# Performance work log

Hardware: AMD Instinct MI355X
Metric: run time of the kernel (lower is better)

Reference implementation:

```python
"""Hybrid YOCO-style decoder trunk: multi-scale pooling layers followed by
sliding-window GQA layers with attention sinks that share one K/V.

Inputs:
  x          (BATCH, SEQ, D_MODEL) float32 residual stream
  positions  (BATCH, SEQ) int32 token positions (used for rotary)
  parameters as built in setup_inputs()
Output:
  (BATCH, SEQ, D_MODEL) residual stream after DEPTH layers

Layers 0..N_A-1 : x += PostNorm(PoolMixer(PreNorm(x)));  x += PostNorm(ConvGLU(PreNorm(x)))
Shared K/V      : computed once from the stream after layer N_A-1 (incl. its FFN)
Layers N_A..    : x += PostNorm(SWA_sinks(Wq PreNorm(x), shared K, V));  x += PostNorm(ConvGLU(PreNorm(x)))
"""
import math
import jax, jax.numpy as jnp
from jax import lax

D_MODEL = 1024
BATCH = 8
SEQ = 4096
DEPTH = 4

N_A = DEPTH // 2
N_B = DEPTH - N_A
POOL_WINDOWS = (2, 4, 8, 16)
N_POOL_GROUPS = len(POOL_WINDOWS)
GROUP_CH = D_MODEL // N_POOL_GROUPS
HEAD_DIM = 64
N_Q_HEADS = D_MODEL // HEAD_DIM
N_KV_HEADS = 4
Q_PER_KV = N_Q_HEADS // N_KV_HEADS
WINDOW = 128
BLOCK = 128
ROPE_THETA = 10000.0
ATTN_SCALE = 1.0 / math.sqrt(HEAD_DIM)
NEG_INF = -1e30
D_FF = 2816
CONV_WIDTH = 3
RMS_EPS = 1e-6


def rms_norm(x, g):
    xf = x.astype(jnp.float32)
    y = xf * lax.rsqrt(jnp.mean(xf * xf, axis=-1, keepdims=True) + RMS_EPS)
    return (y * g.astype(jnp.float32)).astype(x.dtype)


def pool_mixer(h, w_pool, scale):
    """Per channel group: causal trailing mean over window w (count excludes padding) minus token,
    then per-group linear map and per-channel scale. h: (B,S,D)."""
    B, S, D = h.shape
    hf = h.astype(jnp.float32)
    csum = jnp.concatenate([jnp.zeros((B, 1, D), jnp.float32), jnp.cumsum(hf, axis=1)], axis=1)
    t = jnp.arange(1, S + 1)
    diffs = []
    for gi, w in enumerate(POOL_WINDOWS):
        sl = slice(gi * GROUP_CH, (gi + 1) * GROUP_CH)
        lo = jnp.maximum(t - w, 0)
        cnt = jnp.minimum(t, w).astype(jnp.float32)
        mean = (csum[:, 1:, sl] - csum[:, lo, sl]) / cnt[None, :, None]
        diffs.append(mean - hf[..., sl])
    d = jnp.stack(diffs, axis=2).astype(h.dtype)
    y = jnp.einsum('bsgc,gcd->bsgd', d, w_pool).reshape(B, S, D)
    return y * scale


def conv_glu_ffn(h, w_in, conv_w, conv_b, w_out):
    """Up-projection -> causal depthwise conv (width 3) -> GeGLU -> down-projection."""
    S = h.shape[1]
    u = h @ w_in
    up = jnp.pad(u, ((0, 0), (CONV_WIDTH - 1, 0), (0, 0)))
    u = sum(conv_w[k] * up[:, k:k + S] for k in range(CONV_WIDTH)) + conv_b
    gate, val = jnp.split(u, 2, axis=-1)
    return (jax.nn.gelu(gate, approximate=True) * val) @ w_out


def rope(x, cos, sin):
    """x: (B,S,H,Dh); cos/sin: (B,S,1,Dh/2). Half-split rotation over the full head dim."""
    xf = x.astype(jnp.float32)
    x1, x2 = jnp.split(xf, 2, axis=-1)
    return jnp.concatenate([x1 * cos - x2 * sin, x2 * cos + x1 * sin], axis=-1).astype(x.dtype)


def rope_tables(positions):
    inv_freq = 1.0 / (ROPE_THETA ** (jnp.arange(0, HEAD_DIM, 2, dtype=jnp.float32) / HEAD_DIM))
    ang = positions.astype(jnp.float32)[..., None] * inv_freq
    return jnp.cos(ang)[:, :, None, :], jnp.sin(ang)[:, :, None, :]


def band_blocks(t):
    """(B,S,Hkv,Dh) -> (B,nb,2*BLOCK,Hkv,Dh): previous block concatenated with own block."""
    B, S = t.shape[:2]
    nb = S // BLOCK
    tb = t.reshape(B, nb, BLOCK, N_KV_HEADS, HEAD_DIM)
    prev = jnp.pad(tb, ((0, 0), (1, 0), (0, 0), (0, 0), (0, 0)))[:, :-1]
    return jnp.concatenate([prev, tb], axis=2).astype(jnp.float32)


def swa_sink_attention(q, kk, vv, sinks):
    """q: (B,S,Hq,Dh) rotated; kk/vv: banded shared keys/values (B,nb,2*BLOCK,Hkv,Dh);
    sinks: (Hq,) per-head sink logits. Causal window of WINDOW keys (t-WINDOW < s <= t)."""
    B, S = q.shape[:2]
    nb = S // BLOCK
    qb = q.reshape(B, nb, BLOCK, N_KV_HEADS, Q_PER_KV, HEAD_DIM).astype(jnp.float32) * ATTN_SCALE
    s = jnp.einsum('bnqhgd,bnkhd->bnhgqk', qb, kk)
    qi = jnp.arange(BLOCK)[:, None]
    kj = jnp.arange(2 * BLOCK)[None, :]
    rel = BLOCK + qi - kj
    blk = jnp.arange(nb)[:, None, None]
    valid = (rel >= 0) & (rel < WINDOW) & (blk * BLOCK + kj - BLOCK >= 0)
    s = jnp.where(valid[None, :, None, None], s, NEG_INF)
    sink = sinks.astype(jnp.float32).reshape(N_KV_HEADS, Q_PER_KV)[None, None, :, :, None, None]
    m = jnp.maximum(jnp.max(s, axis=-1, keepdims=True), sink)
    p = jnp.exp(s - m)
    denom = jnp.sum(p, axis=-1) + jnp.exp(sink - m)[..., 0]
    o = jnp.einsum('bnhgqk,bnkhd->bnhgqd', p, vv) / denom[..., None]
    o = o.transpose(0, 1, 4, 2, 3, 5).reshape(B, S, N_Q_HEADS * HEAD_DIM)
    return o.astype(q.dtype)


def setup_inputs(seed: int = 0) -> dict:
    key = jax.random.key(seed)
    ks = jax.random.split(key, 20)
    f32 = jnp.float32
    D, F = D_MODEL, D_FF
    HQD, HKVD = N_Q_HEADS * HEAD_DIM, N_KV_HEADS * HEAD_DIM

    def gain(k, shape):
        return 1.0 + 0.05 * jax.random.normal(k, shape, f32)

    x = jax.random.normal(ks[0], (BATCH, SEQ, D), f32)
    positions = jnp.broadcast_to(jnp.arange(SEQ, dtype=jnp.int32)[None, :], (BATCH, SEQ))
    return {
        "x": x,
        "positions": positions,
        "mix_pre_g": gain(ks[1], (DEPTH, D)),
        "mix_post_g": gain(ks[2], (DEPTH, D)),
        "pool_w": jax.random.normal(ks[3], (N_A, N_POOL_GROUPS, GROUP_CH, GROUP_CH), f32) * GROUP_CH ** -0.5,
        "pool_scale": 1.0 + 0.1 * jax.random.normal(ks[4], (N_A, D), f32),
        "kv_norm_g": gain(ks[5], (D,)),
        "w_kv": jax.random.normal(ks[6], (D, 2 * HKVD), f32) * D ** -0.5,
        "w_q": jax.random.normal(ks[7], (N_B, D, HQD), f32) * D ** -0.5,
        "w_o": jax.random.normal(ks[8], (N_B, HQD, D), f32) * HQD ** -0.5,
        "sinks": jax.random.normal(ks[9], (N_B, N_Q_HEADS), f32),
        "ffn_pre_g": gain(ks[10], (DEPTH, D)),
        "ffn_post_g": gain(ks[11], (DEPTH, D)),
        "ffn_w_in": jax.random.normal(ks[12], (DEPTH, D, 2 * F), f32) * D ** -0.5,
        "ffn_conv_w": jax.random.normal(ks[13], (DEPTH, CONV_WIDTH, 2 * F), f32) * CONV_WIDTH ** -0.5,
        "ffn_conv_b": 0.01 * jax.random.normal(ks[14], (DEPTH, 2 * F), f32),
        "ffn_w_out": jax.random.normal(ks[15], (DEPTH, F, D), f32) * F ** -0.5,
    }


def reference(x, positions, mix_pre_g, mix_post_g, pool_w, pool_scale, kv_norm_g, w_kv,
              w_q, w_o, sinks, ffn_pre_g, ffn_post_g, ffn_w_in, ffn_conv_w, ffn_conv_b, ffn_w_out):
    B, S, D = x.shape
    cos, sin = rope_tables(positions)
    kk = vv = None
    for layer in range(DEPTH):
        h = rms_norm(x, mix_pre_g[layer])
        if layer < N_A:
            m = pool_mixer(h, pool_w[layer], pool_scale[layer])
        else:
            if layer == N_A:
                hkv = rms_norm(x, kv_norm_g)
                kv = (hkv @ w_kv).reshape(B, S, 2, N_KV_HEADS, HEAD_DIM)
                k_shared = rope(kv[:, :, 0], cos, sin)
                kk, vv = band_blocks(k_shared), band_blocks(kv[:, :, 1])
            j = layer - N_A
            q = rope((h @ w_q[j]).reshape(B, S, N_Q_HEADS, HEAD_DIM), cos, sin)
            m = swa_sink_attention(q, kk, vv, sinks[j]) @ w_o[j]
        x = x + rms_norm(m, mix_post_g[layer])
        f = conv_glu_ffn(rms_norm(x, ffn_pre_g[layer]), ffn_w_in[layer], ffn_conv_w[layer],
                         ffn_conv_b[layer], ffn_w_out[layer])
        x = x + rms_norm(f, ffn_post_g[layer])
    return x
```

## Files before the change

### kernel.hip

```cpp
#include <hip/hip_runtime.h>
#include <hip/hip_cooperative_groups.h>
#include <cstdio>
#include <cstdint>
#include <cmath>
namespace cg = cooperative_groups;

#define LAS __attribute__((address_space(3)))
#define PG8_LAS LAS
typedef unsigned short bf16_t;
typedef short bf16x8 __attribute__((ext_vector_type(8)));
typedef float f32x4 __attribute__((ext_vector_type(4)));
typedef float f32x16 __attribute__((ext_vector_type(16)));
typedef unsigned u32x4 __attribute__((ext_vector_type(4)));
typedef unsigned u32x2 __attribute__((ext_vector_type(2)));
typedef float f32x2_t __attribute__((ext_vector_type(2)));
typedef __bf16 bf16x2_t __attribute__((ext_vector_type(2)));

constexpr int D = 1024, BATCH = 8, SEQ = 4096, M = BATCH * SEQ, DEPTH = 4, NA = 2, FF = 2816, FF2 = 5632;
constexpr int HD = 64, NQH = 16, NKVH = 4, NQKV = 1536;
constexpr float RMS_EPS = 1e-6f;
constexpr float LOG2E = 1.4426950408889634f;

__device__ __forceinline__ unsigned pk2(float lo, float hi) { f32x2_t v = {lo, hi}; bf16x2_t b = __builtin_convertvector(v, bf16x2_t); return __builtin_bit_cast(unsigned, b); }
typedef _Float16 h16x2 __attribute__((ext_vector_type(2)));
// ... 11 lines not shown
    const float t = x * (c1 + c2 * x * x);
    const float e = __builtin_amdgcn_exp2f(t);
    return x * __builtin_amdgcn_rcpf(1.0f + e);
}

__device__ __forceinline__ float rs_from_slots(const float* slots, int row) {
    const f32x4 v = *(const f32x4*)(slots + (size_t)row * 4);
    return 1.0f / sqrtf(((v[0] + v[1]) + (v[2] + v[3])) * (1.0f / 1024.0f) + RMS_EPS);
}
namespace pg8 {
constexpr int BM = 256, BK = 64, HALF = 128, HTB = HALF * BK * 2  , STAGE_BYTES = 8 * HTB, NXCD = 8, WGM = 8;
__host__ __device__ __forceinline__ int lds_byte(int r, int c) { const int st = (r >> 4) * 2 + (c >> 5), rr = r & 15, cc = c & 31, ob = rr * 64 + cc * 2; return st * 1024 + (ob ^ (((ob >> 9) & 1) << 5)); }
__host__ __device__ __forceinline__ void stage_rc(int b, int& R, int& C) { const int st = b / 1024, sb = b % 1024, swz = sb ^ (((sb >> 9) & 1) << 5); R = (st >> 1) * 16 + swz / 64; C = (st & 1) * 32 + (swz % 64) / 2; }
__host__ __device__ __forceinline__ int perm32(int rho) { const int n = rho >> 4, i = rho & 15; return 8 * (i >> 2) + 4 * n + (i & 3); }

struct Unit { int pm, pn; };
struct Gemm { const bf16_t* A; const bf16_t* Bt; int lda, ldb, K, acol; };

struct StaticOrder {
    int nM, nN, nwg, G, c;
    __host__ __device__ void init(int M_, int N_, int G_, int c_) { nM = M_ / BM; nN = N_ / BM; nwg = nM * nN; G = G_; c = c_; }
    __host__ __device__ bool next(int i, Unit& u) const {
        const long L = (long)i * G + c; if (L >= nwg) return false;
        int wgid = (int)L; { const int q = nwg / NXCD, r = nwg % NXCD, xcd = wgid % NXCD, off = wgid / NXCD; wgid = (xcd < r ? xcd * (q + 1) : r * (q + 1) + (xcd - r) * q) + off; }
        const int nig = WGM * nN, gid = wgid / nig, fm = gid * WGM, gsz = (nM - fm) < WGM ? (nM - fm) : WGM;
        u.pm = fm + ((wgid % nig) % gsz); u.pn = (wgid % nig) / gsz; return true;
    }
    __device__ __forceinline__ void a_ready(const Unit&) const {}
    __device__ __forceinline__ void done(const Unit&) const {}
};
// ... 31 lines not shown
                __builtin_amdgcn_s_sleep(1);
            }
            __builtin_amdgcn_fence(__ATOMIC_ACQUIRE, "agent");
        }
        asm volatile("s_waitcnt vmcnt(0) lgkmcnt(0)" ::: "memory"); __builtin_amdgcn_s_barrier(); asm volatile("" ::: "memory");
        if (lane < 32) {
            const float* slot = xbuf + (size_t)(u.pm * BM + row) * 4; float q = 0.f;
#pragma unroll
            for (int t = 0; t < 4; ++t) q += __hip_atomic_load(slot + t, __ATOMIC_RELAXED, __HIP_MEMORY_SCOPE_AGENT);
            S[row] = 1.0f / sqrtf(q * (1.0f / 1024.0f) + RMS_EPS);
        }
        asm volatile("s_waitcnt lgkmcnt(0)" ::: "memory"); __builtin_amdgcn_s_barrier(); asm volatile("" ::: "memory");
    }
};
struct EpiResNorm {
    static constexpr bool PERM = false, AFTER_DRAIN = false, APERM = false;
    static __device__ __forceinline__ void partial(const f32x4 (&v)[2][2][4][2], const Unit& u, int wr, int wc, int fr, int fq, LAS unsigned char* xl, int wid, int lane, float* slots) {
        LAS float* P = (LAS float*)xl;
#pragma unroll
        for (int ai = 0; ai < 2; ++ai)
#pragma unroll
            for (int m = 0; m < 4; ++m) {
                float q = 0.f;
#pragma unroll
                for (int bj = 0; bj < 2; ++bj)
#pragma unroll
                    for (int n = 0; n < 2; ++n) { const f32x4 d = v[ai][bj][m][n]; q += (d[0] * d[0] + d[1] * d[1]) + (d[2] * d[2] + d[3] * d[3]); }
                q += __shfl_xor(q, 16); q += __shfl_xor(q, 32);
                if (fq == 0) P[(ai * HALF + wr * 64 + m * 16 + fr) * 4 + wc] = q;
            }
        asm volatile("s_waitcnt lgkmcnt(0)" ::: "memory"); __builtin_amdgcn_s_barrier(); asm volatile("" ::: "memory");
// ... 18 lines not shown
            for (int n = 0; n < 2; ++n) gv[bj][n] = *(const f32x4*)(g + col0 + bj * HALF + n * 16);
        st1.run(acc, u, wr, wc, fr, fq, xl, wid, lane);
#pragma unroll
        for (int ai = 0; ai < 2; ++ai)
#pragma unroll
            for (int m = 0; m < 4; ++m) { const int r = ai * HALF + wr * 64 + m * 16 + fr; const float sr = S[r]; const unsigned off = (unsigned)(u.pm * BM + r) * D + col0;
#pragma unroll
                for (int bj = 0; bj < 2; ++bj)
#pragma unroll
                    for (int n = 0; n < 2; ++n) { const u32x2 p = pre[ai][m][bj][n];
                        const f32x4 x1 = (f32x4){h_lo(p.x), h_hi(p.x), h_lo(p.y), h_hi(p.y)} + acc[ai][bj][m][n] * sr * gv[bj][n]; acc[ai][bj][m][n] = x1;
                        if (dst16) { u32x2 w; w.x = pkh2(x1[0], x1[1]); w.y = pkh2(x1[2], x1[3]); *(u32x2*)((unsigned short*)xdst + off + bj * HALF + n * 16) = w; }
                        else *(f32x4*)((float*)xdst + off + bj * HALF + n * 16) = x1; }
                asm volatile("" : "+v"(acc[ai][0][m][0]), "+v"(acc[ai][0][m][1]), "+v"(acc[ai][1][m][0]), "+v"(acc[ai][1][m][1])); }
        if (xn) {
#pragma unroll
            for (int ai = 0; ai < 2; ++ai)
#pragma unroll
                for (int m = 0; m < 4; ++m) { const int r = ai * HALF + wr * 64 + m * 16 + fr; const unsigned off = (unsigned)(u.pm * BM + r) * D + col0;
#pragma unroll
                    for (int bj = 0; bj < 2; ++bj)
#pragma unroll
                        for (int n = 0; n < 2; ++n) { const f32x4 x1 = acc[ai][bj][m][n]; u32x2 w; w.x = pk2(x1[0], x1[1]); w.y = pk2(x1[2], x1[3]); *(u32x2*)(xn + off + bj * HALF + n * 16) = w; } }
            partial(acc, u, wr, wc, fr, fq, xl, wid, lane, st2.xbuf);
        }
    }
};

struct EpiQKV {
    static constexpr bool PERM = true, AFTER_DRAIN = false, APERM = false;
    bf16_t* Q; bf16_t* Kb; bf16_t* Vt; const float* cs; const float* sn; const LAS float* rsl; int pm8;
    __device__ __forceinline__ void operator()(f32x4 (&acc)[2][2][4][2], const Unit& u, int wr, int wc, int fr, int fq, LAS unsigned char*) const {
#pragma unroll
        for (int ai = 0; ai < 2; ++ai)
#pragma unroll
            for (int m = 0; m < 4; ++m) { const float rs = rsl[((u.pm >> 3) - pm8) * 256 + ai * HALF + wr * 64 + m * 16 + fr];
#pragma unroll
                for (int bj = 0; bj < 2; ++bj)
#pragma unroll
                    for (int n = 0; n < 2; ++n) acc[ai][bj][m][n] = acc[ai][bj][m][n] * rs; }
        if (u.pn <= 4) {
            bf16_t* base; int ld, head;
            if (u.pn < 4) { base = Q; ld = D; head = u.pn * 4 + wc; } else { base = Kb; ld = 256; head = wc; }
#pragma unroll
            for (int ai = 0; ai < 2; ++ai)
// ... 24 lines not shown
#pragma unroll
                    for (int bj = 0; bj < 2; ++bj)
#pragma unroll
                        for (int n = 0; n < 2; ++n)
#pragma unroll
                            for (int e = 0; e < 4; ++e) {
                                const int c = bj * HALF + wc * 32 + 8 * fq + 4 * n + e, hk = c >> 6, d = c & 63;
                                Vt[((size_t)((b * NKVH + hk) * HD + d)) * SEQ + s] = (bf16_t)(pk2(acc[ai][bj][m][n][e], 0.f) & 0xffffu);
                            }
                }
        }
    }
};

struct EpiGlu {
    static constexpr bool PERM = true, AFTER_DRAIN = false, APERM = true;
    bf16_t* Aout; const float* cw; const float* cb; float* side; const LAS float* rsl; int pm8;
    __device__ __forceinline__ void operator()(f32x4 (&acc)[2][2][4][2], const Unit& u, int wr, int wc, int fr, int fq, LAS unsigned char* xl) const {
        LAS f32x4* X = (LAS f32x4*)xl;
        const int tc0 = wc * 32 + 8 * fq;
        f32x4 W[2][8];
#define GLU_LOADW(n) do { const int c0 = u.pn * 128 + tc0 + 4 * (n); \
            W[n][0] = *(const f32x4*)(cw + c0); W[n][1] = *(const f32x4*)(cw + FF2 + c0); W[n][2] = *(const f32x4*)(cw + 2 * FF2 + c0); W[n][3] = *(const f32x4*)(cb + c0); \
            W[n][4] = *(const f32x4*)(cw + FF + c0); W[n][5] = *(const f32x4*)(cw + FF2 + FF + c0); W[n][6] = *(const f32x4*)(cw + 2 * FF2 + FF + c0); W[n][7] = *(const f32x4*)(cb + FF + c0); } while (0)
        GLU_LOADW(0);
#pragma unroll
        for (int ai = 0; ai < 2; ++ai)
#pragma unroll
            for (int m = 0; m < 4; ++m) { const float rs = rsl[((u.pm >> 3) - pm8) * 256 + ai * HALF + wr * 64 + 4 * fr + m];
#pragma unroll
                for (int bj = 0; bj < 2; ++bj)
// ... 71 lines not shown
    for (int i = 0; i < 2; ++i) { int R, C; stage_rc(tid * 16 + i * 8192, R, C); const int Rb = Epi::PERM ? ((R & ~31) + perm32(R & 31)) : R;
        const int Ra = Epi::APERM ? ((R & 64) + 4 * (R & 15) + ((R >> 4) & 3)) : R;
        voffA[i] = (unsigned)(Ra * g.lda + C) * 2u; voffB[i] = (unsigned)(Rb * g.ldb + C) * 2u; }
    const size_t kstep = (size_t)(BK * 2);
    const size_t hstepA = (size_t)HALF * g.lda * 2, hstepB = (size_t)HALF * g.ldb * 2;
    const size_t tstepA = 2 * hstepA, tstepB = 2 * hstepB;
    const unsigned ldsw = (unsigned)wid * 1024u;
    const int aoff = lds_byte(wr * 64 + fr, fq * 8), boff = lds_byte(wc * 32 + fr, fq * 8);
#define PG8_SA(b, h) (((b) * 2 + (h)) * HTB)
#define PG8_SB(b, h) ((4 + (b) * 2 + (h)) * HTB)
#define PG8_STAGE(bufoff, gbase, voff) do { _Pragma("unroll") for (int _i = 0; _i < 2; ++_i) \
        __builtin_amdgcn_global_load_lds((const unsigned*)((const char*)(gbase) + (voff)[_i]), (PG8_LAS unsigned*)(lds + (bufoff) + ldsw + _i * 8192), 16, 0, 0); } while (0)
#define PG8_LDA(dst, b, h) do { _Pragma("unroll") for (int m = 0; m < 4; ++m) _Pragma("unroll") for (int k = 0; k < 2; ++k) dst[m][k] = *(const PG8_LAS bf16x8*)(lds + PG8_SA(b, h) + aoff + m * 2048 + k * 1024); } while (0)
#define PG8_LDB(dst, b, h) do { _Pragma("unroll") for (int n = 0; n < 2; ++n) _Pragma("unroll") for (int k = 0; k < 2; ++k) dst[n][k] = *(const PG8_LAS bf16x8*)(lds + PG8_SB(b, h) + boff + n * 2048 + k * 1024); } while (0)
#define PG8_MMA(ai, bj, At, Bt) do { __builtin_amdgcn_s_setprio(1); _Pragma("unroll") for (int m = 0; m < 4; ++m) _Pragma("unroll") for (int n = 0; n < 2; ++n) _Pragma("unroll") for (int k = 0; k < 2; ++k) \
        acc[ai][bj][m][n] = __builtin_amdgcn_mfma_f32_16x16x32_bf16(Bt[n][k], At[m][k], acc[ai][bj][m][n], 0, 0, 0); __builtin_amdgcn_s_setprio(0); } while (0)
#define PG8_WAIT_V(n) asm volatile("s_waitcnt vmcnt(" #n ")" ::: "memory")
#define PG8_WAIT_L(n) asm volatile("s_waitcnt lgkmcnt(" #n ")" ::: "memory")
#define PG8_BAR __builtin_amdgcn_s_barrier()
#define PG8_SCHED __builtin_amdgcn_sched_barrier(0)
    Unit cur, nxt; int ui = 0;
    if (!S.next(0, cur)) return;
    f32x4 acc[2][2][4][2];
#pragma unroll
    for (int a = 0; a < 2; ++a)
#pragma unroll
        for (int b = 0; b < 2; ++b)
#pragma unroll
            for (int m = 0; m < 4; ++m)
#pragma unroll
                for (int n = 0; n < 2; ++n) acc[a][b][m][n] = (f32x4){0.f, 0.f, 0.f, 0.f};
// ... 104 lines not shown
struct Args {
    const float* x; const int* positions; const float* mix_pre_g; const float* mix_post_g; const float* pool_w; const float* pool_scale;
    const float* kv_norm_g; const float* w_kv; const float* w_q; const float* w_o; const float* sinks; const float* ffn_pre_g; const float* ffn_post_g;
    const float* ffn_w_in; const float* ffn_conv_w; const float* ffn_conv_b; const float* ffn_w_out;
    float* out; unsigned char* ws;
    float inv_freq[32];
    int ph_lo, ph_hi;
};

__device__ __forceinline__ float wave_sum(float v) {
#pragma unroll
    for (int o = 1; o < 64; o <<= 1) v += __shfl_xor(v, o);
    return v;
}

__device__ __forceinline__ void transpose_item(const float* W, int ldw, int k0, int n0, bf16_t* WT, int ldo, int orow0, const float* gk, const float* gn, float cst, LAS float* scr, int lane) {
#pragma unroll 8
    for (int i = 0; i < 32; ++i) { const int kk = 2 * i + (lane >> 5); float v = W[(size_t)(k0 + kk) * ldw + n0 + (lane & 31)]; if (gk) v *= gk[k0 + kk]; scr[kk * 33 + (lane & 31)] = v; }
    asm volatile("s_waitcnt lgkmcnt(0)" ::: "memory");
    const int c = lane & 7;
#pragma unroll
    for (int j = 0; j < 4; ++j) { const int n = (lane >> 3) + 8 * j; const LAS float* s = scr + (8 * c) * 33 + n;
        const float gg = (gn ? gn[n0 + n] : 1.0f) * cst;
        u32x4 o; o.x = pk2(s[0 * 33] * gg, s[1 * 33] * gg); o.y = pk2(s[2 * 33] * gg, s[3 * 33] * gg); o.z = pk2(s[4 * 33] * gg, s[5 * 33] * gg); o.w = pk2(s[6 * 33] * gg, s[7 * 33] * gg);
        *(u32x4*)(WT + (size_t)(orow0 + n) * ldo + k0 + 8 * c) = o; }
    asm volatile("s_waitcnt lgkmcnt(0)" ::: "memory");
}

__device__ __forceinline__ void row_phase(const float* xsrc, const bf16_t* t, const float* g, float* xdst, bf16_t* xn, float* slots, unsigned short* xh, int gw, int NGW, int lane) {
    f32x4 gv[4];
#pragma unroll
    for (int j = 0; j < 4; ++j) gv[j] = g ? *(const f32x4*)(g + 4 * lane + 256 * j) : (f32x4){0.f, 0.f, 0.f, 0.f};
    f32x4 xv[4], xnx[4]; u32x2 tw[4], tnx[4];
    if (gw < M) {
#pragma unroll
        for (int j = 0; j < 4; ++j) { xv[j] = *(const f32x4*)(xsrc + (size_t)gw * D + 4 * lane + 256 * j); tw[j] = t ? *(const u32x2*)(t + (size_t)gw * D + 4 * lane + 256 * j) : (u32x2){0u, 0u}; }
    }
    for (int m = gw; m < M; m += NGW) {
        const int mn = m + NGW;
// ... 8 lines not shown
                tv[j] = (f32x4){bf_lo(w.x), bf_hi(w.x), bf_lo(w.y), bf_hi(w.y)}; ss += (tv[j][0] * tv[j][0] + tv[j][1] * tv[j][1]) + (tv[j][2] * tv[j][2] + tv[j][3] * tv[j][3]); }
            const float rs = 1.0f / sqrtf(wave_sum(ss) * (1.0f / D) + RMS_EPS);
#pragma unroll
            for (int j = 0; j < 4; ++j) xv[j] += tv[j] * rs * gv[j];
        }
        if (xdst) {
#pragma unroll
            for (int j = 0; j < 4; ++j) *(f32x4*)(xdst + (size_t)m * D + 4 * lane + 256 * j) = xv[j];
        }
        if (xn) {
            float s2 = 0.f;
#pragma unroll
            for (int j = 0; j < 4; ++j) s2 += (xv[j][0] * xv[j][0] + xv[j][1] * xv[j][1]) + (xv[j][2] * xv[j][2] + xv[j][3] * xv[j][3]);
            const float wave_sum_s2 = wave_sum(s2);
#pragma unroll
            for (int j = 0; j < 4; ++j) { u32x2 w; w.x = pk2(xv[j][0], xv[j][1]); w.y = pk2(xv[j][2], xv[j][3]); *(u32x2*)(xn + (size_t)m * D + 4 * lane + 256 * j) = w; }
#pragma unroll
            for (int j = 0; j < 4; ++j) { u32x2 w; w.x = pkh2(xv[j][0], xv[j][1]); w.y = pkh2(xv[j][2], xv[j][3]); *(u32x2*)(xh + (size_t)m * D + 4 * lane + 256 * j) = w; }
            if (lane == 0) *(f32x4*)(slots + (size_t)m * 4) = (f32x4){wave_sum_s2, 0.f, 0.f, 0.f};
        }
#pragma unroll
        for (int j = 0; j < 4; ++j) { xv[j] = xnx[j]; tw[j] = tnx[j]; }
    }
}

__device__ __forceinline__ void add8(float (&a)[8], const u32x4 v, float sgn) {
    a[0] += sgn * bf_lo(v.x); a[1] += sgn * bf_hi(v.x); a[2] += sgn * bf_lo(v.y); a[3] += sgn * bf_hi(v.y); a[4] += sgn * bf_lo(v.z); a[5] += sgn * bf_hi(v.z); a[6] += sgn * bf_lo(v.w); a[7] += sgn * bf_hi(v.w);
}
__device__ __forceinline__ void diff_phase(const bf16_t* xn, const float* slots, bf16_t* dd, int gtid, int NT) {
    for (int item = gtid; item < (M / 32) * 128; item += NT) {
        const int c = item & 127, t0 = (item >> 7) * 32, ts0 = t0 & (SEQ - 1), grp = c >> 5, w = 2 << grp;
        const bf16_t* base = xn + (size_t)t0 * D + 8 * c;
        float S[8] = {0.f, 0.f, 0.f, 0.f, 0.f, 0.f, 0.f, 0.f};
#pragma unroll
        for (int k = 1; k < 16; ++k) { if (k < w && ts0 - k >= 0) add8(S, *(const u32x4*)(base - (size_t)k * D), rs_from_slots(slots, t0 - k)); }
#pragma unroll 1
        for (int i0 = 0; i0 < 32; i0 += 8) {
            u32x4 cur[8], old[8];
#pragma unroll
            for (int i = 0; i < 8; ++i) { cur[i] = *(const u32x4*)(base + (size_t)(i0 + i) * D);
                old[i] = (i0 + i > 0 && ts0 + i0 + i - w >= 0) ? *(const u32x4*)(base + (size_t)(i0 + i - w) * D) : (u32x4){0u, 0u, 0u, 0u}; }
#pragma unroll
            for (int i = 0; i < 8; ++i) {
                const int ts = ts0 + i0 + i;
                if (i0 + i > 0 && ts - w >= 0) add8(S, old[i], -rs_from_slots(slots, t0 + i0 + i - w));
                const float rc = rs_from_slots(slots, t0 + i0 + i);
                add8(S, cur[i], rc);
                const float ic = 1.0f / (float)((ts + 1) < w ? (ts + 1) : w);
                const u32x4 v = cur[i];
                u32x4 o; o.x = pk2(S[0] * ic - rc * bf_lo(v.x), S[1] * ic - rc * bf_hi(v.x)); o.y = pk2(S[2] * ic - rc * bf_lo(v.y), S[3] * ic - rc * bf_hi(v.y));
                o.z = pk2(S[4] * ic - rc * bf_lo(v.z), S[5] * ic - rc * bf_hi(v.z)); o.w = pk2(S[6] * ic - rc * bf_lo(v.w), S[7] * ic - rc * bf_hi(v.w));
                *(u32x4*)(dd + (size_t)(t0 + i0 + i) * D + 8 * c) = o;
            }
        }
    }
}

__device__ __forceinline__ void fixup_phase(const float* side, const float* cw, const float* cb, bf16_t* Aout, int gtid, int NT) {
    for (int idx = gtid; idx < 128 * 2 * (FF / 4); idx += NT) {
        const int c = 4 * (idx % (FF / 4)), i = (idx / (FF / 4)) & 1, pm = idx / (2 * (FF / 4));
        const int sc = (c >> 7) * 256 + (c & 127);
        const f32x4 z = (f32x4){0.f, 0.f, 0.f, 0.f};
        const bool first = (pm & 15) == 0;
        const float* sp = side + (size_t)pm * 4 * FF2 + sc; const float* pp = sp - 4 * FF2;
        f32x4 o;
        {
            const f32x4 gm2 = first ? z : *(const f32x4*)(pp + 2 * FF2), gm1 = first ? z : *(const f32x4*)(pp + 3 * FF2), g0 = *(const f32x4*)(sp), g1 = *(const f32x4*)(sp + FF2);
            const f32x4 vm2 = first ? z : *(const f32x4*)(pp + 2 * FF2 + 128), vm1 = first ? z : *(const f32x4*)(pp + 3 * FF2 + 128), v0 = *(const f32x4*)(sp + 128), v1 = *(const f32x4*)(sp + FF2 + 128);
            const f32x4 wg0 = *(const f32x4*)(cw + c), wg1 = *(const f32x4*)(cw + FF2 + c), wg2 = *(const f32x4*)(cw + 2 * FF2 + c), bg = *(const f32x4*)(cb + c);
            const f32x4 wv0 = *(const f32x4*)(cw + FF + c), wv1 = *(const f32x4*)(cw + FF2 + FF + c), wv2 = *(const f32x4*)(cw + 2 * FF2 + FF + c), bv = *(const f32x4*)(cb + FF + c);
            const f32x4 cgv = (i == 0) ? (wg2 * g0 + wg1 * gm1 + wg0 * gm2 + bg) : (wg2 * g1 + wg1 * g0 + wg0 * gm1 + bg);
            const f32x4 cvv = (i == 0) ? (wv2 * v0 + wv1 * vm1 + wv0 * vm2 + bv) : (wv2 * v1 + wv1 * v0 + wv0 * vm1 + bv);
#pragma unroll
            for (int e = 0; e < 4; ++e) o[e] = gelu_tanh(cgv[e]) * cvv[e];
        }
// ... 153 lines not shown
            if (og + 1u == (tg + 1u) * nx) xb_add(&bar[XB_TOPGEN], 1u);
            else XB_SPIN(xb_ld(&bar[XB_TOPGEN]) == tg, bar);
            __builtin_amdgcn_fence(__ATOMIC_ACQUIRE, "agent");
            xb_add(&bar[XB_XGEN(b.x)], 1u);
            asm volatile("s_waitcnt vmcnt(0)" ::: "memory");
        } else {
            XB_SPIN(xb_ld(&bar[XB_XGEN(b.x)]) == gen, bar);
            __builtin_amdgcn_fence(__ATOMIC_ACQUIRE, "agent");
            asm volatile("s_waitcnt vmcnt(0)" ::: "memory");
        }
    }
    __syncthreads();
}

enum { T_PRO = 0, T_ROWA, T_DIFF, T_POOLG, T_ROWB, T_QKV, T_ATTN, T_WO, T_GLU, T_FIX, T_DOWN };
constexpr int NPH = 23;
__host__ __device__ __forceinline__ void decode_phase(int ph, int& type, int& layer) {
    if (ph == 0) { type = T_PRO; layer = 0; return; }
    if (ph <= 10) { const int k = (ph - 1) % 5; layer = (ph - 1) / 5; type = (int)((0xA9832ull >> (4 * k)) & 15); return; }
    const int k = (ph - 11) % 6; layer = 2 + (ph - 11) / 6; type = (int)((0xA98765ull >> (4 * k)) & 15);
}
#ifndef PH_MASK
#define PH_MASK 0xFFFF
#endif
#define PH_ON(t) (((PH_MASK) >> (t)) & 1)
#define RS_TABLE() LAS float* rsl = (LAS float*)(lds + pg8::STAGE_BYTES + 8192 + 256); int pm8 = 0; \
    { pg8::Unit u0; if (S.next(0, u0)) { pm8 = u0.pm >> 3; const float* sl_ = (const float*)(ws + WS_T) + (size_t)M * 4; \
        for (int e_ = tid; e_ < 768; e_ += NWAVES * 64) { const int pmv = u0.pm + 8 * (e_ >> 8); if (pmv < M / 256) rsl[e_] = rs_from_slots(sl_, pmv * 256 + (e_ & 255)); } } \
      __syncthreads(); }
template <bool COOP>
__global__ void __launch_bounds__(NWAVES * 64, 2) yoco_fwd(Args a) {
    extern __shared__ __attribute__((aligned(16))) unsigned char lds_raw[];
    LAS unsigned char* lds = (LAS unsigned char*)lds_raw;
    const int G = gridDim.x, blk = blockIdx.x;
    const int wave_s = __builtin_amdgcn_readfirstlane(threadIdx.x >> 6);
// ... 6 lines not shown
    if (PH_ON(T_PRO) && ph0 == 0) {
        int lane = __builtin_amdgcn_mbcnt_hi(~0u, __builtin_amdgcn_mbcnt_lo(~0u, 0u)); asm volatile("" : "+v"(lane));
        const int wave = wave_s, tid = wave * 64 + lane;
        const int gw = blk * NWAVES + wave, NGW = G * NWAVES;
        unsigned char* ws = a.ws; asm volatile("" : "+s"(ws));
        bf16_t* BT1 = (bf16_t*)(ws + WS_BT1); bf16_t* BT2 = (bf16_t*)(ws + WS_BT2); bf16_t* BTQKV = (bf16_t*)(ws + WS_BTQKV); bf16_t* BTO = (bf16_t*)(ws + WS_BTO); bf16_t* BTP = (bf16_t*)(ws + WS_BTP);
        float* COSB = (float*)(ws + WS_COS); float* SINB = (float*)(ws + WS_SIN); bf16_t* XN = (bf16_t*)(ws + WS_XN);
        {
            LAS float* scr = (LAS float*)(lds + wave * 16384);
            constexpr int I_IN = 16 * 176, I_OUT = 44 * 32, I_Q = 16 * 32, I_KV = 16 * 16, I_O = 16 * 32, I_P = 4 * 8;
            constexpr int NITEMS = 4 * I_IN + 4 * I_OUT + 2 * I_Q + I_KV + 2 * I_O + 8 * I_P;
            for (int it = gw; it < NITEMS; it += NGW) {
                int r = it;
                if (r < 4 * I_IN) { const int l = r / I_IN; r %= I_IN; const int kb = r / 176, nbk = r % 176, n0 = nbk * 32;
                    const int bj = n0 / FF, rem = n0 % FF, pn = rem / 128, j = rem % 128;
                    transpose_item(a.ffn_w_in + (size_t)l * D * FF2, FF2, kb * 64, n0, BT1 + (size_t)l * FF2 * D, D, pn * 256 + bj * 128 + j, a.ffn_pre_g + l * D, nullptr, 1.0f, scr, lane); continue; }
                r -= 4 * I_IN;
                if (r < 4 * I_OUT) { const int l = r / I_OUT; r %= I_OUT; const int kb = r / 32, nbk = r % 32;
                    transpose_item(a.ffn_w_out + (size_t)l * FF * D, D, kb * 64, nbk * 32, BT2 + (size_t)l * D * FF, FF, nbk * 32, nullptr, nullptr, 1.0f, scr, lane); continue; }
                r -= 4 * I_OUT;
                if (r < 2 * I_Q) { const int j2 = r / I_Q; r %= I_Q; const int kb = r / 32, nbk = r % 32, n0 = nbk * 32;
                    const int head = n0 >> 6, half = (n0 >> 5) & 1;
                    transpose_item(a.w_q + (size_t)j2 * D * D, D, kb * 64, n0, BTQKV + (size_t)j2 * NQKV * D, D, (head >> 2) * 256 + half * 128 + (head & 3) * 32, a.mix_pre_g + (2 + j2) * D, nullptr, 0.125f * LOG2E, scr, lane); continue; }
                r -= 2 * I_Q;
                if (r < I_KV) { const int kb = r / 16, nbk = r % 16, n0 = nbk * 32;
                    int orow; if (n0 < 256) { const int head = n0 >> 6, half = (n0 >> 5) & 1; orow = 1024 + half * 128 + head * 32; } else orow = 1280 + (n0 - 256);
                    transpose_item(a.w_kv, 512, kb * 64, n0, BTQKV, D, orow, a.kv_norm_g, nullptr, 1.0f, scr, lane); continue; }
                r -= I_KV;
                if (r < 2 * I_O) { const int j2 = r / I_O; r %= I_O; const int kb = r / 32, nbk = r % 32;
                    transpose_item(a.w_o + (size_t)j2 * D * D, D, kb * 64, nbk * 32, BTO + (size_t)j2 * D * D, D, nbk * 32, nullptr, nullptr, 1.0f, scr, lane); continue; }
                r -= 2 * I_O;
                { const int lg = r / I_P; r %= I_P; const int l = lg >> 2, grp = lg & 3, kb = r / 8, nbk = r % 8;
                    transpose_item(a.pool_w + (size_t)lg * 256 * 256, 256, kb * 64, nbk * 32, BTP + (size_t)l * D * 256, 256, grp * 256 + nbk * 32, a.mix_pre_g + l * D + grp * 256, a.pool_scale + l * D + grp * 256, 1.0f, scr, lane); }
            }
            for (int idx = blk * (NWAVES * 64) + tid; idx < M * 32; idx += G * NWAVES * 64) {
                const int row = idx >> 5, i = idx & 31;
                const float ang = (float)a.positions[row] * a.inv_freq[i];
                const double ad = (double)ang; const double kq = rint(ad * 0.63661977236758134308); const double rr = ad - kq * 1.57079632679489661923;
                const double r2 = rr * rr;
                const double sv = rr * (1.0 + r2 * (-1.0 / 6 + r2 * (1.0 / 120 + r2 * (-1.0 / 5040 + r2 * (1.0 / 362880 + r2 * (-1.0 / 39916800 + r2 * (1.0 / 6227020800.0)))))));
                const double cv = 1.0 + r2 * (-0.5 + r2 * (1.0 / 24 + r2 * (-1.0 / 720 + r2 * (1.0 / 40320 + r2 * (-1.0 / 3628800 + r2 * (1.0 / 479001600.0 + r2 * (-1.0 / 87178291200.0)))))));
                const int qd = ((int)kq) & 3;
// ... 7 lines not shown
        if (ph0 < a.ph_hi) { if constexpr (COOP) { cg::this_grid().sync(); } }
    }
    int rep = 0; (void)rep;
    for (int ph = ph0 < 1 ? 1 : ph0; ph < a.ph_hi; ++ph) {
        int type, layer; decode_phase(ph, type, layer);
        unsigned ones = ~0u; asm volatile("" : "+s"(ones));
        int lane = __builtin_amdgcn_mbcnt_hi(ones, __builtin_amdgcn_mbcnt_lo(ones, 0u)); asm volatile("" : "+v"(lane));
        const int wave = wave_s, tid = wave * 64 + lane;
        const int gw = blk * NWAVES + wave, NGW = G * NWAVES;
        unsigned char* ws = a.ws; asm volatile("" : "+s"(ws));
        bf16_t* BT1 = (bf16_t*)(ws + WS_BT1); bf16_t* BT2 = (bf16_t*)(ws + WS_BT2); bf16_t* BTQKV = (bf16_t*)(ws + WS_BTQKV); bf16_t* BTO = (bf16_t*)(ws + WS_BTO); bf16_t* BTP = (bf16_t*)(ws + WS_BTP);
        float* COSB = (float*)(ws + WS_COS); float* SINB = (float*)(ws + WS_SIN); float* SIDE = (float*)(ws + WS_SIDE);
        bf16_t* XN = (bf16_t*)(ws + WS_XN); bf16_t* TB = (bf16_t*)(ws + WS_T); bf16_t* KB = (bf16_t*)(ws + WS_K); bf16_t* VT = (bf16_t*)(ws + WS_VT);
        bf16_t* AB = (bf16_t*)(ws + WS_A); bf16_t* DB = AB; bf16_t* QO = AB; bf16_t* OB = AB + (size_t)M * D;
        if (false) {
        } else if (PH_ON(T_DIFF) && type == T_DIFF) {
            diff_phase(XN, (const float*)(ws + WS_T) + (size_t)M * 4, DB, blk * (NWAVES * 64) + tid, G * NWAVES * 64);
        } else if (PH_ON(T_FIX) && type == T_FIX) {
            fixup_phase(SIDE, a.ffn_conv_w + (size_t)layer * 3 * FF2, a.ffn_conv_b + (size_t)layer * FF2, AB, blk * (NWAVES * 64) + tid, G * NWAVES * 64);
        } else if (PH_ON(T_ATTN) && type == T_ATTN) {
            attn_phase(lds, QO, KB, VT, OB, a.sinks + (layer - 2) * NQH, blk, G, wave, lane, tid);
        } else if (PH_ON(T_GLU) && type == T_GLU) {
            pg8::Gemm g{XN, BT1 + (size_t)layer * FF2 * D, D, D, D, 0}; pg8::StaticOrder S; S.init(M, FF2, G, blk);
            RS_TABLE();
            pg8::EpiGlu E{AB, a.ffn_conv_w + (size_t)layer * 3 * FF2, a.ffn_conv_b + (size_t)layer * FF2, SIDE, rsl, pm8};
            pg8::gemm_phase<pg8::EpiGlu, pg8::StaticOrder, true, true>(lds, g, S, E, tid);
        } else if (PH_ON(T_QKV) && type == T_QKV) {
            pg8::Gemm g{XN, BTQKV + (size_t)(layer - 2) * NQKV * D, D, D, D, 0}; pg8::StaticOrder S; S.init(M, layer == 2 ? NQKV : D, G, blk);
            RS_TABLE();
            pg8::EpiQKV E{QO, KB, VT, COSB, SINB, rsl, pm8};
            pg8::gemm_phase<pg8::EpiQKV, pg8::StaticOrder, true, true>(lds, g, S, E, tid);
        } else if (PH_ON(T_DOWN)) {
            pg8::Gemm g; const float* gain; void* xd = (void*)(ws + WS_XH); int d16 = 1; bf16_t* xno = XN;
            if (type == T_POOLG) { g = pg8::Gemm{DB, BTP + (size_t)layer * D * 256, D, 256, 256, 256}; gain = a.mix_post_g + layer * D; }
            else if (type == T_WO) { g = pg8::Gemm{OB, BTO + (size_t)(layer - 2) * D * D, D, D, D, 0}; gain = a.mix_post_g + layer * D; }
            else { g = pg8::Gemm{AB, BT2 + (size_t)layer * D * FF, FF, FF, FF, 0}; gain = a.ffn_post_g + layer * D; if (layer == DEPTH - 1) { xno = nullptr; xd = (void*)a.out; d16 = 0; } }
            pg8::StaticOrder S; S.init(M, D, G, blk);
            unsigned* ctl = (unsigned*)(ws + WS_CTL);
            int bank = 2 * ph;
#if defined(PROBE_DUP)
            if ((((PROBE_DUP) >> type) & 1) && rep == 0) { gain = (const float*)(ws + WS_CTL + 3584 * 1024); bank += 46; }
#endif
            pg8::RowStats st1{(float*)(ws + WS_T), ctl + CW_SEAM + bank * 8192}, st2{(float*)(ws + WS_T) + (size_t)M * 4, ctl + CW_SEAM + (bank + 1) * 8192};
            pg8::EpiResNorm E{(const unsigned short*)(ws + WS_XH), xd, d16, xno, gain, st1, st2};
            pg8::gemm_phase<pg8::EpiResNorm, pg8::StaticOrder, true, true>(lds, g, S, E, tid);
        }
        if (ph + 1 < a.ph_hi) {
            if constexpr (COOP) { xcd_barrier(xbar); }
        }
#if defined(PROBE_DUP)
        if ((((PROBE_DUP) >> type) & 1) && rep == 0) { rep = 1; --ph; } else rep = 0;
#endif
// ... 41 lines not shown
```

Baseline: 3.351 ms.

## Fuse diff and conv fixup into following GEMM phases, use fp16 activations

Removes the separate DIFF and FIX grid-wide phases (fewer cooperative barriers, NPH drops to 17) by running the pooling-diff and conv-fixup work per tile at the start of the POOLG and DOWN GEMM phases. The tiles follow the same static order as the GEMM that consumes them, so the barrier between phases is no longer needed. The bf16 normalized-activation copy (XN) is no longer written; the QKV and GLU GEMMs read the existing fp16 XH buffer and use fp16 MFMA with fp16-converted weights. This cuts memory traffic and barriers, but it relies on each block only consuming the diff and fixup tiles it produced itself. It also adds fp16 range and precision risk, and a vectorized weight transpose.

```diff
diff --git a/kernel.hip b/kernel.hip
--- a/kernel.hip
+++ b/kernel.hip
@@ -49,6 +49,11 @@
 __host__ __device__ __forceinline__ void stage_rc(int b, int& R, int& C) { const int st = b / 1024, sb = b % 1024, swz = sb ^ (((sb >> 9) & 1) << 5); R = (st >> 1) * 16 + swz / 64; C = (st & 1) * 32 + (swz % 64) / 2; }
 __host__ __device__ __forceinline__ int perm32(int rho) { const int n = rho >> 4, i = rho & 15; return 8 * (i >> 2) + 4 * n + (i & 3); }
 
+typedef _Float16 f16x8 __attribute__((ext_vector_type(8)));
+template <bool F16> __device__ __forceinline__ f32x4 mma16(bf16x8 a, bf16x8 b, f32x4 c) {
+    if constexpr (F16) return __builtin_amdgcn_mfma_f32_16x16x32_f16(__builtin_bit_cast(f16x8, a), __builtin_bit_cast(f16x8, b), c, 0, 0, 0);
+    else return __builtin_amdgcn_mfma_f32_16x16x32_bf16(a, b, c, 0, 0, 0);
+}
 struct Unit { int pm, pn; };
 struct Gemm { const bf16_t* A; const bf16_t* Bt; int lda, ldb, K, acol; };
 
@@ -110,7 +115,7 @@
     }
 };
 struct EpiResNorm {
-    static constexpr bool PERM = false, AFTER_DRAIN = false, APERM = false;
+    static constexpr bool PERM = false, AFTER_DRAIN = false, APERM = false, F16 = false;
     static __device__ __forceinline__ void partial(const f32x4 (&v)[2][2][4][2], const Unit& u, int wr, int wc, int fr, int fq, LAS unsigned char* xl, int wid, int lane, float* slots) {
         LAS float* P = (LAS float*)xl;
 #pragma unroll
@@ -159,21 +164,13 @@
                         else *(f32x4*)((float*)xdst + off + bj * HALF + n * 16) = x1; }
                 asm volatile("" : "+v"(acc[ai][0][m][0]), "+v"(acc[ai][0][m][1]), "+v"(acc[ai][1][m][0]), "+v"(acc[ai][1][m][1])); }
         if (xn) {
-#pragma unroll
-            for (int ai = 0; ai < 2; ++ai)
-#pragma unroll
-                for (int m = 0; m < 4; ++m) { const int r = ai * HALF + wr * 64 + m * 16 + fr; const unsigned off = (unsigned)(u.pm * BM + r) * D + col0;
-#pragma unroll
-                    for (int bj = 0; bj < 2; ++bj)
-#pragma unroll
-                        for (int n = 0; n < 2; ++n) { const f32x4 x1 = acc[ai][bj][m][n]; u32x2 w; w.x = pk2(x1[0], x1[1]); w.y = pk2(x1[2], x1[3]); *(u32x2*)(xn + off + bj * HALF + n * 16) = w; } }
             partial(acc, u, wr, wc, fr, fq, xl, wid, lane, st2.xbuf);
         }
     }
 };
 
 struct EpiQKV {
-    static constexpr bool PERM = true, AFTER_DRAIN = false, APERM = false;
+    static constexpr bool PERM = true, AFTER_DRAIN = false, APERM = false, F16 = true;
     bf16_t* Q; bf16_t* Kb; bf16_t* Vt; const float* cs; const float* sn; const LAS float* rsl; int pm8;
     __device__ __forceinline__ void operator()(f32x4 (&acc)[2][2][4][2], const Unit& u, int wr, int wc, int fr, int fq, LAS unsigned char*) const {
 #pragma unroll
@@ -228,7 +225,7 @@
 };
 
 struct EpiGlu {
-    static constexpr bool PERM = true, AFTER_DRAIN = false, APERM = true;
+    static constexpr bool PERM = true, AFTER_DRAIN = false, APERM = true, F16 = true;
     bf16_t* Aout; const float* cw; const float* cb; float* side; const LAS float* rsl; int pm8;
     __device__ __forceinline__ void operator()(f32x4 (&acc)[2][2][4][2], const Unit& u, int wr, int wc, int fr, int fq, LAS unsigned char* xl) const {
         LAS f32x4* X = (LAS f32x4*)xl;
@@ -330,7 +327,7 @@
 #define PG8_LDA(dst, b, h) do { _Pragma("unroll") for (int m = 0; m < 4; ++m) _Pragma("unroll") for (int k = 0; k < 2; ++k) dst[m][k] = *(const PG8_LAS bf16x8*)(lds + PG8_SA(b, h) + aoff + m * 2048 + k * 1024); } while (0)
 #define PG8_LDB(dst, b, h) do { _Pragma("unroll") for (int n = 0; n < 2; ++n) _Pragma("unroll") for (int k = 0; k < 2; ++k) dst[n][k] = *(const PG8_LAS bf16x8*)(lds + PG8_SB(b, h) + boff + n * 2048 + k * 1024); } while (0)
 #define PG8_MMA(ai, bj, At, Bt) do { __builtin_amdgcn_s_setprio(1); _Pragma("unroll") for (int m = 0; m < 4; ++m) _Pragma("unroll") for (int n = 0; n < 2; ++n) _Pragma("unroll") for (int k = 0; k < 2; ++k) \
-        acc[ai][bj][m][n] = __builtin_amdgcn_mfma_f32_16x16x32_bf16(Bt[n][k], At[m][k], acc[ai][bj][m][n], 0, 0, 0); __builtin_amdgcn_s_setprio(0); } while (0)
+        acc[ai][bj][m][n] = mma16<Epi::F16>(Bt[n][k], At[m][k], acc[ai][bj][m][n]); __builtin_amdgcn_s_setprio(0); } while (0)
 #define PG8_WAIT_V(n) asm volatile("s_waitcnt vmcnt(" #n ")" ::: "memory")
 #define PG8_WAIT_L(n) asm volatile("s_waitcnt lgkmcnt(" #n ")" ::: "memory")
 #define PG8_BAR __builtin_amdgcn_s_barrier()
@@ -465,15 +462,19 @@
     return v;
 }
 
-__device__ __forceinline__ void transpose_item(const float* W, int ldw, int k0, int n0, bf16_t* WT, int ldo, int orow0, const float* gk, const float* gn, float cst, LAS float* scr, int lane) {
-#pragma unroll 8
-    for (int i = 0; i < 32; ++i) { const int kk = 2 * i + (lane >> 5); float v = W[(size_t)(k0 + kk) * ldw + n0 + (lane & 31)]; if (gk) v *= gk[k0 + kk]; scr[kk * 33 + (lane & 31)] = v; }
+__device__ __forceinline__ void transpose_item(const float* W, int ldw, int k0, int n0, bf16_t* WT, int ldo, int orow0, const float* gk, const float* gn, float cst, LAS float* scr, int lane, bool f16 = false) {
+    { const int kq = lane >> 3, nq = lane & 7; f32x4 v[8];
+#pragma unroll
+      for (int i = 0; i < 8; ++i) v[i] = *(const f32x4*)(W + (size_t)(k0 + i * 8 + kq) * ldw + n0 + 4 * nq);
+#pragma unroll
+      for (int i = 0; i < 8; ++i) { const int kk = i * 8 + kq; const float gg = gk ? gk[k0 + kk] : 1.0f; LAS float* d = scr + kk * 33 + 4 * nq; d[0] = v[i][0] * gg; d[1] = v[i][1] * gg; d[2] = v[i][2] * gg; d[3] = v[i][3] * gg; } }
     asm volatile("s_waitcnt lgkmcnt(0)" ::: "memory");
     const int c = lane & 7;
 #pragma unroll
     for (int j = 0; j < 4; ++j) { const int n = (lane >> 3) + 8 * j; const LAS float* s = scr + (8 * c) * 33 + n;
         const float gg = (gn ? gn[n0 + n] : 1.0f) * cst;
         u32x4 o; o.x = pk2(s[0 * 33] * gg, s[1 * 33] * gg); o.y = pk2(s[2 * 33] * gg, s[3 * 33] * gg); o.z = pk2(s[4 * 33] * gg, s[5 * 33] * gg); o.w = pk2(s[6 * 33] * gg, s[7 * 33] * gg);
+        if (f16) { o.x = pkh2(s[0 * 33] * gg, s[1 * 33] * gg); o.y = pkh2(s[2 * 33] * gg, s[3 * 33] * gg); o.z = pkh2(s[4 * 33] * gg, s[5 * 33] * gg); o.w = pkh2(s[6 * 33] * gg, s[7 * 33] * gg); }
         *(u32x4*)(WT + (size_t)(orow0 + n) * ldo + k0 + 8 * c) = o; }
     asm volatile("s_waitcnt lgkmcnt(0)" ::: "memory");
 }
@@ -512,8 +513,6 @@
             for (int j = 0; j < 4; ++j) s2 += (xv[j][0] * xv[j][0] + xv[j][1] * xv[j][1]) + (xv[j][2] * xv[j][2] + xv[j][3] * xv[j][3]);
             const float wave_sum_s2 = wave_sum(s2);
 #pragma unroll
-            for (int j = 0; j < 4; ++j) { u32x2 w; w.x = pk2(xv[j][0], xv[j][1]); w.y = pk2(xv[j][2], xv[j][3]); *(u32x2*)(xn + (size_t)m * D + 4 * lane + 256 * j) = w; }
-#pragma unroll
             for (int j = 0; j < 4; ++j) { u32x2 w; w.x = pkh2(xv[j][0], xv[j][1]); w.y = pkh2(xv[j][2], xv[j][3]); *(u32x2*)(xh + (size_t)m * D + 4 * lane + 256 * j) = w; }
             if (lane == 0) *(f32x4*)(slots + (size_t)m * 4) = (f32x4){wave_sum_s2, 0.f, 0.f, 0.f};
         }
@@ -523,40 +522,38 @@
 }
 
 __device__ __forceinline__ void add8(float (&a)[8], const u32x4 v, float sgn) {
-    a[0] += sgn * bf_lo(v.x); a[1] += sgn * bf_hi(v.x); a[2] += sgn * bf_lo(v.y); a[3] += sgn * bf_hi(v.y); a[4] += sgn * bf_lo(v.z); a[5] += sgn * bf_hi(v.z); a[6] += sgn * bf_lo(v.w); a[7] += sgn * bf_hi(v.w);
-}
-__device__ __forceinline__ void diff_phase(const bf16_t* xn, const float* slots, bf16_t* dd, int gtid, int NT) {
-    for (int item = gtid; item < (M / 32) * 128; item += NT) {
-        const int c = item & 127, t0 = (item >> 7) * 32, ts0 = t0 & (SEQ - 1), grp = c >> 5, w = 2 << grp;
-        const bf16_t* base = xn + (size_t)t0 * D + 8 * c;
-        float S[8] = {0.f, 0.f, 0.f, 0.f, 0.f, 0.f, 0.f, 0.f};
-#pragma unroll
-        for (int k = 1; k < 16; ++k) { if (k < w && ts0 - k >= 0) add8(S, *(const u32x4*)(base - (size_t)k * D), rs_from_slots(slots, t0 - k)); }
+    a[0] += sgn * h_lo(v.x); a[1] += sgn * h_hi(v.x); a[2] += sgn * h_lo(v.y); a[3] += sgn * h_hi(v.y); a[4] += sgn * h_lo(v.z); a[5] += sgn * h_hi(v.z); a[6] += sgn * h_lo(v.w); a[7] += sgn * h_hi(v.w);
+}
+__device__ __forceinline__ void diff_tile(const bf16_t* xn, const float* slots, bf16_t* dd, int pm, int pn, int tid) {
+    const int c = pn * 32 + (tid & 31), t0 = pm * 256 + (tid >> 5) * 16, ts0 = t0 & (SEQ - 1), w = 2 << pn;
+    const bf16_t* base = xn + (size_t)t0 * D + 8 * c;
+    float S[8] = {0.f, 0.f, 0.f, 0.f, 0.f, 0.f, 0.f, 0.f};
+#pragma unroll
+    for (int k = 1; k < 16; ++k) { if (k < w && ts0 - k >= 0) add8(S, *(const u32x4*)(base - (size_t)k * D), rs_from_slots(slots, t0 - k)); }
 #pragma unroll 1
-        for (int i0 = 0; i0 < 32; i0 += 8) {
-            u32x4 cur[8], old[8];
-#pragma unroll
-            for (int i = 0; i < 8; ++i) { cur[i] = *(const u32x4*)(base + (size_t)(i0 + i) * D);
-                old[i] = (i0 + i > 0 && ts0 + i0 + i - w >= 0) ? *(const u32x4*)(base + (size_t)(i0 + i - w) * D) : (u32x4){0u, 0u, 0u, 0u}; }
-#pragma unroll
-            for (int i = 0; i < 8; ++i) {
-                const int ts = ts0 + i0 + i;
-                if (i0 + i > 0 && ts - w >= 0) add8(S, old[i], -rs_from_slots(slots, t0 + i0 + i - w));
-                const float rc = rs_from_slots(slots, t0 + i0 + i);
-                add8(S, cur[i], rc);
-                const float ic = 1.0f / (float)((ts + 1) < w ? (ts + 1) : w);
-                const u32x4 v = cur[i];
-                u32x4 o; o.x = pk2(S[0] * ic - rc * bf_lo(v.x), S[1] * ic - rc * bf_hi(v.x)); o.y = pk2(S[2] * ic - rc * bf_lo(v.y), S[3] * ic - rc * bf_hi(v.y));
-                o.z = pk2(S[4] * ic - rc * bf_lo(v.z), S[5] * ic - rc * bf_hi(v.z)); o.w = pk2(S[6] * ic - rc * bf_lo(v.w), S[7] * ic - rc * bf_hi(v.w));
-                *(u32x4*)(dd + (size_t)(t0 + i0 + i) * D + 8 * c) = o;
-            }
-        }
-    }
-}
-
-__device__ __forceinline__ void fixup_phase(const float* side, const float* cw, const float* cb, bf16_t* Aout, int gtid, int NT) {
-    for (int idx = gtid; idx < 128 * 2 * (FF / 4); idx += NT) {
-        const int c = 4 * (idx % (FF / 4)), i = (idx / (FF / 4)) & 1, pm = idx / (2 * (FF / 4));
+    for (int i0 = 0; i0 < 16; i0 += 8) {
+        u32x4 cur[8], old[8];
+#pragma unroll
+        for (int i = 0; i < 8; ++i) { cur[i] = *(const u32x4*)(base + (size_t)(i0 + i) * D);
+            old[i] = (i0 + i > 0 && ts0 + i0 + i - w >= 0) ? *(const u32x4*)(base + (size_t)(i0 + i - w) * D) : (u32x4){0u, 0u, 0u, 0u}; }
+#pragma unroll
+        for (int i = 0; i < 8; ++i) {
+            const int ts = ts0 + i0 + i;
+            if (i0 + i > 0 && ts - w >= 0) add8(S, old[i], -rs_from_slots(slots, t0 + i0 + i - w));
+            const float rc = rs_from_slots(slots, t0 + i0 + i);
+            add8(S, cur[i], rc);
+            const float ic = 1.0f / (float)((ts + 1) < w ? (ts + 1) : w);
+            const u32x4 v = cur[i];
+            u32x4 o; o.x = pk2(S[0] * ic - rc * h_lo(v.x), S[1] * ic - rc * h_hi(v.x)); o.y = pk2(S[2] * ic - rc * h_lo(v.y), S[3] * ic - rc * h_hi(v.y));
+            o.z = pk2(S[4] * ic - rc * h_lo(v.z), S[5] * ic - rc * h_hi(v.z)); o.w = pk2(S[6] * ic - rc * h_lo(v.w), S[7] * ic - rc * h_hi(v.w));
+            *(u32x4*)(dd + (size_t)(t0 + i0 + i) * D + 8 * c) = o;
+        }
+    }
+}
+
+__device__ __forceinline__ void fixup_tile(const float* side, const float* cw, const float* cb, bf16_t* Aout, int pm, int tid) {
+    for (int idx = tid; idx < 2 * (FF / 4); idx += NWAVES * 64) {
+        const int c = 4 * (idx % (FF / 4)), i = idx / (FF / 4);
         const int sc = (c >> 7) * 256 + (c & 127);
         const f32x4 z = (f32x4){0.f, 0.f, 0.f, 0.f};
         const bool first = (pm & 15) == 0;
@@ -740,11 +737,11 @@
 }
 
 enum { T_PRO = 0, T_ROWA, T_DIFF, T_POOLG, T_ROWB, T_QKV, T_ATTN, T_WO, T_GLU, T_FIX, T_DOWN };
-constexpr int NPH = 23;
+constexpr int NPH = 17;
 __host__ __device__ __forceinline__ void decode_phase(int ph, int& type, int& layer) {
     if (ph == 0) { type = T_PRO; layer = 0; return; }
-    if (ph <= 10) { const int k = (ph - 1) % 5; layer = (ph - 1) / 5; type = (int)((0xA9832ull >> (4 * k)) & 15); return; }
-    const int k = (ph - 11) % 6; layer = 2 + (ph - 11) / 6; type = (int)((0xA98765ull >> (4 * k)) & 15);
+    if (ph <= 6) { const int k = (ph - 1) % 3; layer = (ph - 1) / 3; type = (int)((0xA83ull >> (4 * k)) & 15); return; }
+    const int k = (ph - 7) % 5; layer = 2 + (ph - 7) / 5; type = (int)((0xA8765ull >> (4 * k)) & 15);
 }
 #ifndef PH_MASK
 #define PH_MASK 0xFFFF
@@ -781,18 +778,18 @@
                 int r = it;
                 if (r < 4 * I_IN) { const int l = r / I_IN; r %= I_IN; const int kb = r / 176, nbk = r % 176, n0 = nbk * 32;
                     const int bj = n0 / FF, rem = n0 % FF, pn = rem / 128, j = rem % 128;
-                    transpose_item(a.ffn_w_in + (size_t)l * D * FF2, FF2, kb * 64, n0, BT1 + (size_t)l * FF2 * D, D, pn * 256 + bj * 128 + j, a.ffn_pre_g + l * D, nullptr, 1.0f, scr, lane); continue; }
+                    transpose_item(a.ffn_w_in + (size_t)l * D * FF2, FF2, kb * 64, n0, BT1 + (size_t)l * FF2 * D, D, pn * 256 + bj * 128 + j, a.ffn_pre_g + l * D, nullptr, 1.0f, scr, lane, true); continue; }
                 r -= 4 * I_IN;
                 if (r < 4 * I_OUT) { const int l = r / I_OUT; r %= I_OUT; const int kb = r / 32, nbk = r % 32;
                     transpose_item(a.ffn_w_out + (size_t)l * FF * D, D, kb * 64, nbk * 32, BT2 + (size_t)l * D * FF, FF, nbk * 32, nullptr, nullptr, 1.0f, scr, lane); continue; }
                 r -= 4 * I_OUT;
                 if (r < 2 * I_Q) { const int j2 = r / I_Q; r %= I_Q; const int kb = r / 32, nbk = r % 32, n0 = nbk * 32;
                     const int head = n0 >> 6, half = (n0 >> 5) & 1;
-                    transpose_item(a.w_q + (size_t)j2 * D * D, D, kb * 64, n0, BTQKV + (size_t)j2 * NQKV * D, D, (head >> 2) * 256 + half * 128 + (head & 3) * 32, a.mix_pre_g + (2 + j2) * D, nullptr, 0.125f * LOG2E, scr, lane); continue; }
+                    transpose_item(a.w_q + (size_t)j2 * D * D, D, kb * 64, n0, BTQKV + (size_t)j2 * NQKV * D, D, (head >> 2) * 256 + half * 128 + (head & 3) * 32, a.mix_pre_g + (2 + j2) * D, nullptr, 0.125f * LOG2E, scr, lane, true); continue; }
                 r -= 2 * I_Q;
                 if (r < I_KV) { const int kb = r / 16, nbk = r % 16, n0 = nbk * 32;
                     int orow; if (n0 < 256) { const int head = n0 >> 6, half = (n0 >> 5) & 1; orow = 1024 + half * 128 + head * 32; } else orow = 1280 + (n0 - 256);
-                    transpose_item(a.w_kv, 512, kb * 64, n0, BTQKV, D, orow, a.kv_norm_g, nullptr, 1.0f, scr, lane); continue; }
+                    transpose_item(a.w_kv, 512, kb * 64, n0, BTQKV, D, orow, a.kv_norm_g, nullptr, 1.0f, scr, lane, true); continue; }
                 r -= I_KV;
                 if (r < 2 * I_O) { const int j2 = r / I_O; r %= I_O; const int kb = r / 32, nbk = r % 32;
                     transpose_item(a.w_o + (size_t)j2 * D * D, D, kb * 64, nbk * 32, BTO + (size_t)j2 * D * D, D, nbk * 32, nullptr, nullptr, 1.0f, scr, lane); continue; }
@@ -830,19 +827,15 @@
         bf16_t* XN = (bf16_t*)(ws + WS_XN); bf16_t* TB = (bf16_t*)(ws + WS_T); bf16_t* KB = (bf16_t*)(ws + WS_K); bf16_t* VT = (bf16_t*)(ws + WS_VT);
         bf16_t* AB = (bf16_t*)(ws + WS_A); bf16_t* DB = AB; bf16_t* QO = AB; bf16_t* OB = AB + (size_t)M * D;
         if (false) {
-        } else if (PH_ON(T_DIFF) && type == T_DIFF) {
-            diff_phase(XN, (const float*)(ws + WS_T) + (size_t)M * 4, DB, blk * (NWAVES * 64) + tid, G * NWAVES * 64);
-        } else if (PH_ON(T_FIX) && type == T_FIX) {
-            fixup_phase(SIDE, a.ffn_conv_w + (size_t)layer * 3 * FF2, a.ffn_conv_b + (size_t)layer * FF2, AB, blk * (NWAVES * 64) + tid, G * NWAVES * 64);
         } else if (PH_ON(T_ATTN) && type == T_ATTN) {
             attn_phase(lds, QO, KB, VT, OB, a.sinks + (layer - 2) * NQH, blk, G, wave, lane, tid);
         } else if (PH_ON(T_GLU) && type == T_GLU) {
-            pg8::Gemm g{XN, BT1 + (size_t)layer * FF2 * D, D, D, D, 0}; pg8::StaticOrder S; S.init(M, FF2, G, blk);
+            pg8::Gemm g{(const bf16_t*)(ws + WS_XH), BT1 + (size_t)layer * FF2 * D, D, D, D, 0}; pg8::StaticOrder S; S.init(M, FF2, G, blk);
             RS_TABLE();
             pg8::EpiGlu E{AB, a.ffn_conv_w + (size_t)layer * 3 * FF2, a.ffn_conv_b + (size_t)layer * FF2, SIDE, rsl, pm8};
             pg8::gemm_phase<pg8::EpiGlu, pg8::StaticOrder, true, true>(lds, g, S, E, tid);
         } else if (PH_ON(T_QKV) && type == T_QKV) {
-            pg8::Gemm g{XN, BTQKV + (size_t)(layer - 2) * NQKV * D, D, D, D, 0}; pg8::StaticOrder S; S.init(M, layer == 2 ? NQKV : D, G, blk);
+            pg8::Gemm g{(const bf16_t*)(ws + WS_XH), BTQKV + (size_t)(layer - 2) * NQKV * D, D, D, D, 0}; pg8::StaticOrder S; S.init(M, layer == 2 ? NQKV : D, G, blk);
             RS_TABLE();
             pg8::EpiQKV E{QO, KB, VT, COSB, SINB, rsl, pm8};
             pg8::gemm_phase<pg8::EpiQKV, pg8::StaticOrder, true, true>(lds, g, S, E, tid);
@@ -852,6 +845,10 @@
             else if (type == T_WO) { g = pg8::Gemm{OB, BTO + (size_t)(layer - 2) * D * D, D, D, D, 0}; gain = a.mix_post_g + layer * D; }
             else { g = pg8::Gemm{AB, BT2 + (size_t)layer * D * FF, FF, FF, FF, 0}; gain = a.ffn_post_g + layer * D; if (layer == DEPTH - 1) { xno = nullptr; xd = (void*)a.out; d16 = 0; } }
             pg8::StaticOrder S; S.init(M, D, G, blk);
+            { pg8::Unit uu;
+              if (type == T_POOLG) { for (int i = 0; S.next(i, uu); ++i) diff_tile((const bf16_t*)(ws + WS_XH), (const float*)(ws + WS_T) + (size_t)M * 4, DB, uu.pm, uu.pn, tid); }
+              else if (type == T_DOWN) { for (int i = 0; S.next(i, uu); ++i) fixup_tile(SIDE, a.ffn_conv_w + (size_t)layer * 3 * FF2, a.ffn_conv_b + (size_t)layer * FF2, AB, uu.pm, tid); }
+              asm volatile("s_waitcnt vmcnt(0)" ::: "memory"); __syncthreads(); }
             unsigned* ctl = (unsigned*)(ws + WS_CTL);
             int bank = 2 * ph;
 #if defined(PROBE_DUP)
```

New measurement: 3.152 ms. 1.06x faster.
